# Performance work log

Measured on AMD Instinct MI355X. Metric: run time of the kernel, lower is better.

Reference implementation:

```python
"""Hybrid bidirectional encoder block (one layer) applied to two request groups that share the same weights.

Block (sandwich-normalised, adaLN-conditioned, two sub-layers):
  token-mixing sub-layer: u = RMSNorm(h)*(1+scale1)+shift1 ; one combined input projection u @ w_in whose
    columns are split into [q | k | v | B | C | x_in | gate_attn | gate_conv];
    branch A: GQA (32 q heads, 8 kv heads, head_dim 128) with per-head RMS-normalised q/k and 2-D axial rotary
      (first 64 rotary dims <- row t // GRID_W, last 64 <- column t % GRID_W), bidirectional, swept in 128-query blocks;
    branch B: short gated conv y = B * dwconv3(C * x_in) (centred width-3 depthwise conv);
    merge: sigmoid(gate_attn) * A + sigmoid(gate_conv) * B  (both D_MODEL wide), then one output projection w_o;
    h += gate1 * RMSNorm_post(out)
  channel sub-layer: u2 = RMSNorm(h)*(1+scale2)+shift2 ; z = dwconv3(u2 @ w_up) ; SwiGLU ; @ w_down ;
    h += gate2 * RMSNorm_post(.)
  (shift, scale, gate) x 2 come from silu(c) @ w_ada + b_ada per sequence.

Inputs:  x_prompt (BATCH, SEQ, D_MODEL), x_sample (DEC_BATCH, DEC_SEQ, D_MODEL),
         c_prompt (BATCH, D_MODEL), c_sample (DEC_BATCH, D_MODEL), weights stacked over DEPTH.
Outputs: (y_prompt (BATCH, SEQ, D_MODEL), y_sample (DEC_BATCH, DEC_SEQ, D_MODEL)).
"""
import jax, jax.numpy as jnp
from jax import lax
import numpy as np

D_MODEL = 4096
BATCH = 8
SEQ = 2048
DEPTH = 1
DEC_BATCH = 1
DEC_SEQ = 8192

HEAD_DIM = 128
N_HEADS = D_MODEL // HEAD_DIM
N_KV_HEADS = N_HEADS // 4
GQA_GROUP = N_HEADS // N_KV_HEADS
Q_DIM = N_HEADS * HEAD_DIM
KV_DIM = N_KV_HEADS * HEAD_DIM
CONV_DIM = D_MODEL
CONV_WIDTH = 3
D_FF = 11008
GRID_W = 64
Q_BLOCK = 128
ROPE_THETA = 10000.0
AXIAL_DIM = HEAD_DIM // 2
NORM_EPS = 1e-6
IN_SIZES = [Q_DIM, KV_DIM, KV_DIM, CONV_DIM, CONV_DIM, CONV_DIM, D_MODEL, D_MODEL]
IN_COLS = int(sum(IN_SIZES))
IN_SPLITS = [int(v) for v in np.cumsum(IN_SIZES)[:-1]]


def rmsnorm(x, g):
    xf = x.astype(jnp.float32)
    y = xf * lax.rsqrt(jnp.mean(xf * xf, axis=-1, keepdims=True) + NORM_EPS)
    return (y * g.astype(jnp.float32)).astype(x.dtype)


def dwconv3(x, w, b):
    xp = jnp.pad(x, ((0, 0), (1, 1), (0, 0)))
    return xp[:, :-2] * w[0] + xp[:, 1:-1] * w[1] + xp[:, 2:] * w[2] + b


def axial_angles(seq_len, dtype):
    n_rows = seq_len // GRID_W
    rows = jnp.repeat(jnp.arange(n_rows, dtype=jnp.int32), GRID_W)
    cols = jnp.arange(seq_len, dtype=jnp.int32) - rows * GRID_W
    inv_freq = ROPE_THETA ** (-jnp.arange(0, AXIAL_DIM, 2, dtype=jnp.float32) / AXIAL_DIM)
    ang_r = rows.astype(jnp.float32)[:, None] * inv_freq[None, :]
    ang_c = cols.astype(jnp.float32)[:, None] * inv_freq[None, :]
    f = lambda a: (jnp.cos(a)[:, None, :].astype(dtype), jnp.sin(a)[:, None, :].astype(dtype))
    return f(ang_r), f(ang_c)


def rope_half(x, cos, sin):
    h = x.shape[-1] // 2
    x1, x2 = x[..., :h], x[..., h:]
    return jnp.concatenate([x1 * cos - x2 * sin, x2 * cos + x1 * sin], axis=-1)


def axial_rope(x, rc, cc):
    return jnp.concatenate([rope_half(x[..., :AXIAL_DIM], *rc), rope_half(x[..., AXIAL_DIM:], *cc)], axis=-1)


def block_attention(q, k, v):
    b, s = q.shape[0], q.shape[1]
    nb = s // Q_BLOCK
    qb = q.reshape(b, nb, Q_BLOCK, N_KV_HEADS, GQA_GROUP, HEAD_DIM).transpose(1, 0, 2, 3, 4, 5)
    scale = HEAD_DIM ** -0.5

    def one_block(q_blk):
        sc = jnp.einsum('bqkgd,bskd->bkgqs', q_blk, k).astype(jnp.float32) * scale
        p = jax.nn.softmax(sc, axis=-1).astype(v.dtype)
        return jnp.einsum('bkgqs,bskd->bqkgd', p, v)

    out = lax.map(one_block, qb)
    return out.transpose(1, 0, 2, 3, 4, 5).reshape(b, s, Q_DIM)


def encoder_layer(h, c, w_ada, b_ada, g_mix_pre, w_in, g_q, g_k, conv_w, conv_b, w_o, g_mix_post,
                  g_ffn_pre, w_up, ffn_conv_w, ffn_conv_b, w_down, g_ffn_post):
    b, s, _ = h.shape
    mod = jnp.einsum('bd,de->be', jax.nn.silu(c), w_ada) + b_ada
    sh1, sc1, gt1, sh2, sc2, gt2 = jnp.split(mod[:, None, :], 6, axis=-1)

    u = rmsnorm(h, g_mix_pre) * (1 + sc1) + sh1
    proj = jnp.einsum('bsd,de->bse', u, w_in)
    q, k, v, gb, gc, xin, ga_attn, ga_conv = jnp.split(proj, IN_SPLITS, axis=-1)
    q = rmsnorm(q.reshape(b, s, N_HEADS, HEAD_DIM), g_q)
    k = rmsnorm(k.reshape(b, s, N_KV_HEADS, HEAD_DIM), g_k)
    v = v.reshape(b, s, N_KV_HEADS, HEAD_DIM)
    rc, cc = axial_angles(s, h.dtype)
    q = axial_rope(q, rc, cc)
    k = axial_rope(k, rc, cc)
    attn = block_attention(q, k, v)
    conv = gb * dwconv3(gc * xin, conv_w, conv_b)
    merged = jax.nn.sigmoid(ga_attn) * attn + jax.nn.sigmoid(ga_conv) * conv
    out = jnp.einsum('bsd,de->bse', merged, w_o)
    h = h + gt1 * rmsnorm(out, g_mix_post)

    u2 = rmsnorm(h, g_ffn_pre) * (1 + sc2) + sh2
    z = dwconv3(jnp.einsum('bsd,df->bsf', u2, w_up), ffn_conv_w, ffn_conv_b)
    za, zb = jnp.split(z, 2, axis=-1)
    y = jnp.einsum('bsf,fd->bsd', jax.nn.silu(za) * zb, w_down)
    h = h + gt2 * rmsnorm(y, g_ffn_post)
    return h


def setup_inputs(seed: int = 0) -> dict:
    key = jax.random.key(seed)
    ks = jax.random.split(key, 20)
    nrm = lambda k, shape, s: jax.random.normal(k, shape, jnp.float32) * s
    gain = lambda k, shape: 1.0 + 0.05 * jax.random.normal(k, shape, jnp.float32)
    return {
        'x_prompt': nrm(ks[0], (BATCH, SEQ, D_MODEL), 1.0),
        'x_sample': nrm(ks[1], (DEC_BATCH, DEC_SEQ, D_MODEL), 1.0),
        'c_prompt': nrm(ks[2], (BATCH, D_MODEL), 1.0),
        'c_sample': nrm(ks[3], (DEC_BATCH, D_MODEL), 1.0),
        'w_ada': nrm(ks[4], (DEPTH, D_MODEL, 6 * D_MODEL), D_MODEL ** -0.5),
        'b_ada': nrm(ks[5], (DEPTH, 6 * D_MODEL), 0.02),
        'g_mix_pre': gain(ks[6], (DEPTH, D_MODEL)),
        'w_in': nrm(ks[7], (DEPTH, D_MODEL, IN_COLS), D_MODEL ** -0.5),
        'g_q': gain(ks[8], (DEPTH, HEAD_DIM)),
        'g_k': gain(ks[9], (DEPTH, HEAD_DIM)),
        'conv_w': nrm(ks[10], (DEPTH, CONV_WIDTH, CONV_DIM), CONV_WIDTH ** -0.5),
        'conv_b': nrm(ks[11], (DEPTH, CONV_DIM), 0.02),
        'w_o': nrm(ks[12], (DEPTH, D_MODEL, D_MODEL), D_MODEL ** -0.5),
        'g_mix_post': gain(ks[13], (DEPTH, D_MODEL)),
        'g_ffn_pre': gain(ks[14], (DEPTH, D_MODEL)),
        'w_up': nrm(ks[15], (DEPTH, D_MODEL, 2 * D_FF), D_MODEL ** -0.5),
        'ffn_conv_w': nrm(ks[16], (DEPTH, CONV_WIDTH, 2 * D_FF), CONV_WIDTH ** -0.5),
        'ffn_conv_b': nrm(ks[17], (DEPTH, 2 * D_FF), 0.02),
        'w_down': nrm(ks[18], (DEPTH, D_FF, D_MODEL), D_FF ** -0.5),
        'g_ffn_post': gain(ks[19], (DEPTH, D_MODEL)),
    }


def reference(x_prompt, x_sample, c_prompt, c_sample, w_ada, b_ada, g_mix_pre, w_in, g_q, g_k,
              conv_w, conv_b, w_o, g_mix_post, g_ffn_pre, w_up, ffn_conv_w, ffn_conv_b, w_down,
              g_ffn_post):
    hp = x_prompt
    hs = x_sample
    for l in range(DEPTH):
        p = (w_ada[l], b_ada[l], g_mix_pre[l], w_in[l], g_q[l], g_k[l], conv_w[l], conv_b[l], w_o[l],
             g_mix_post[l], g_ffn_pre[l], w_up[l], ffn_conv_w[l], ffn_conv_b[l], w_down[l], g_ffn_post[l])
        hp = encoder_layer(hp, c_prompt, *p)
        hs = encoder_layer(hs, c_sample, *p)
    y_prompt = hp
    y_sample = hs
    return (y_prompt, y_sample)
```

## Files before the change

kernel.hip:

```cpp
#include <hip/hip_runtime.h>
#include <cstdio>
#include <cstdint>
#include <type_traits>

#ifndef MK_PER_PHASE
#define MK_PER_PHASE 0
#endif

#define GAS __attribute__((address_space(1)))
#define LAS __attribute__((address_space(3)))
typedef unsigned short bf16;
typedef short bf16x8 __attribute__((ext_vector_type(8)));
typedef short s16x4 __attribute__((ext_vector_type(4)));
typedef float f32x4 __attribute__((ext_vector_type(4)));
typedef float f32x16 __attribute__((ext_vector_type(16)));
typedef unsigned u32x4 __attribute__((ext_vector_type(4)));
typedef unsigned u32x2 __attribute__((ext_vector_type(2)));
typedef int i32x4 __attribute__((ext_vector_type(4)));

constexpr int DM = 4096, MP = 16384, MS = 8192, MROWS = MP + MS;
constexpr int SEQP = 2048, SEQS = 8192, NSEQ = 9;
constexpr int NIN = 26624, NUP = 22016, DFF = 11008, KVD = 1024;
constexpr int NINA = 8192, NINB = 18432;
#ifndef UP_T8
// ... 703 lines not shown
#define FW_DPP(v, ctrl) __int_as_float(__builtin_amdgcn_update_dpp(0, __float_as_int(v), (ctrl), 0xf, 0xf, true))
#pragma unroll
    for (int e = 0; e < 4; ++e) { float own = x[e], pr;
        pr = FW_DPP(own, 0xB1); own = (lane & 1) ? pr - own : own + pr;
        pr = FW_DPP(own, 0x4E); own = (lane & 2) ? pr - own : own + pr;
        { const float up = FW_DPP(own, 0x104), dn = FW_DPP(own, 0x114); own = (lane & 4) ? dn - own : own + up; }
        { const float up = FW_DPP(own, 0x108), dn = FW_DPP(own, 0x118); own = (lane & 8) ? dn - own : own + up; }
        x[e] = own; }
#undef FW_DPP
    return x;
}
__device__ __forceinline__ void amax_item_h(bool QKP, const float* W, int N, int k0, int nlog0, int nphys0, unsigned* camax, int lane) {
    const float* src = W + (size_t)k0 * N + nlog0 + lane; float v[64];
#pragma unroll
    for (int i = 0; i < 64; ++i) v[i] = src[(size_t)i * N];
    fwht64(v); float m = 0.f;
#pragma unroll
    for (int i = 0; i < 64; ++i) m = fmaxf(m, fabsf(v[i]));
    (void)__hip_atomic_fetch_max(camax + nphys0 + (QKP ? qk_perm6(lane) : lane), __float_as_uint(m), __ATOMIC_RELAXED, __HIP_MEMORY_SCOPE_AGENT);
}
__device__ __forceinline__ void transpose_item_i8_h(bool QKP, const float* W, int K, int N, signed char* W8, int k0, int nlog0, int nphys0, const unsigned* camax, float* swp, int lane) {
    const float* src = W + (size_t)k0 * N + nlog0 + lane; float v[64];
#pragma unroll
    for (int i = 0; i < 64; ++i) v[i] = src[(size_t)i * N];
    fwht64(v);
    const int np = nphys0 + (QKP ? qk_perm6(lane) : lane); const float amax = AMX_SAFETY * __uint_as_float(camax[np]), inv = amax > 0.f ? 127.0f / amax : 0.f;
    GAS u32x4* dst = (GAS u32x4*)(W8 + (size_t)np * K + k0);
#pragma unroll
    for (int q = 0; q < 4; ++q) { u32x4 o; o.x = pack_q8s<true>(v[16 * q], v[16 * q + 1], v[16 * q + 2], v[16 * q + 3], inv); o.y = pack_q8s<true>(v[16 * q + 4], v[16 * q + 5], v[16 * q + 6], v[16 * q + 7], inv);
        o.z = pack_q8s<true>(v[16 * q + 8], v[16 * q + 9], v[16 * q + 10], v[16 * q + 11], inv); o.w = pack_q8s<true>(v[16 * q + 12], v[16 * q + 13], v[16 * q + 14], v[16 * q + 15], inv); dst[q] = o; }
    if (k0 == 0) swp[np] = amax * (1.0f / (127.0f * 64.0f));
}

__device__ __forceinline__ void transpose_item_i8_h2(bool QKP, const float* W, int K, int N, signed char* W8, int k0, int nlog0, int nphys0, const unsigned* camax, float* swp, int lane) {
    const float* src = W + (size_t)k0 * N + nlog0 + lane; float va[64], vb[64];
#pragma unroll
    for (int i = 0; i < 64; ++i) va[i] = src[(size_t)i * N];
#pragma unroll
    for (int i = 0; i < 64; ++i) vb[i] = src[(size_t)(64 + i) * N];
    fwht64(va); fwht64(vb);
    const int np = nphys0 + (QKP ? qk_perm6(lane) : lane); const float amax = AMX_SAFETY * __uint_as_float(camax[np]), inv = amax > 0.f ? 127.0f / amax : 0.f;
    GAS u32x4* dst = (GAS u32x4*)(W8 + (size_t)np * K + k0);
#pragma unroll
    for (int q = 0; q < 4; ++q) { u32x4 o; o.x = pack_q8s<true>(va[16 * q], va[16 * q + 1], va[16 * q + 2], va[16 * q + 3], inv); o.y = pack_q8s<true>(va[16 * q + 4], va[16 * q + 5], va[16 * q + 6], va[16 * q + 7], inv);
        o.z = pack_q8s<true>(va[16 * q + 8], va[16 * q + 9], va[16 * q + 10], va[16 * q + 11], inv); o.w = pack_q8s<true>(va[16 * q + 12], va[16 * q + 13], va[16 * q + 14], va[16 * q + 15], inv); dst[q] = o; }
#pragma unroll
    for (int q = 0; q < 4; ++q) { u32x4 o; o.x = pack_q8s<true>(vb[16 * q], vb[16 * q + 1], vb[16 * q + 2], vb[16 * q + 3], inv); o.y = pack_q8s<true>(vb[16 * q + 4], vb[16 * q + 5], vb[16 * q + 6], vb[16 * q + 7], inv);
        o.z = pack_q8s<true>(vb[16 * q + 8], vb[16 * q + 9], vb[16 * q + 10], vb[16 * q + 11], inv); o.w = pack_q8s<true>(vb[16 * q + 12], vb[16 * q + 13], vb[16 * q + 14], vb[16 * q + 15], inv); dst[4 + q] = o; }
    if (k0 == 0) swp[np] = amax * (1.0f / (127.0f * 64.0f));
}

__device__ __forceinline__ void sincos_d(double a, double& s, double& c) {
    const double TWO_PI_HI = 6.283185307179586, TWO_PI_LO = 2.4492935982947064e-16;
    const double k = __builtin_rint(a * 0.15915494309189535);
    double r = __builtin_fma(-k, TWO_PI_HI, a); r = __builtin_fma(-k, TWO_PI_LO, r);
    const double q = r * 0.25, z = q * q;
    double sp = -1.0 / 1307674368000.0; sp = sp * z + 1.0 / 6227020800.0; sp = sp * z - 1.0 / 39916800.0; sp = sp * z + 1.0 / 362880.0; sp = sp * z - 1.0 / 5040.0; sp = sp * z + 1.0 / 120.0; sp = sp * z - 1.0 / 6.0; sp = sp * z + 1.0;
    double cp = 1.0 / 20922789888000.0; cp = cp * z - 1.0 / 87178291200.0; cp = cp * z + 1.0 / 479001600.0; cp = cp * z - 1.0 / 3628800.0; cp = cp * z + 1.0 / 40320.0; cp = cp * z - 1.0 / 720.0; cp = cp * z + 1.0 / 24.0; cp = cp * z - 0.5; cp = cp * z + 1.0;
    double s1 = q * sp, c1 = cp;
    double s2 = 2.0 * s1 * c1, c2 = 1.0 - 2.0 * s1 * s1;
    s = 2.0 * s2 * c2; c = 1.0 - 2.0 * s2 * s2;
}

__device__ __forceinline__ void phase0(LAS unsigned char* lds_) {
    const ArgsP ap = kargs(); Frame F = make_frame(lds_);
    unsigned char* ws = ap->ws;
    { const int idx = blockIdx.x * 512 + F.tid;
      if (idx < 4096) { const int pos = idx >> 5, f = idx & 31; double inv = 1.0; for (int i = 0; i < f; ++i) inv *= 0.7498942093324558;
          double s, c; sincos_d((double)pos * inv, s, c); float* rope = (float*)(ws + WS_ROPE); rope[idx] = (float)c; rope[4096 + idx] = (float)s; } }
    float* mod = (float*)(ws + WS_MOD);
    {
        LAS float* sc = (LAS float*)(F.lds + F.wave * 6144);
        LAS float* RED = (LAS float*)(F.lds + 49152);
        const int sub = F.lane / 24, c4 = F.lane - 24 * sub; const bool actv = F.lane < 48; const int kw0 = F.wave * 512;
        for (int cb = blockIdx.x; cb < (6 * DM) / 96; cb += F.G) {
            const int n0 = cb * 96;
            f32x4 acc[9];
#pragma unroll
            for (int sq = 0; sq < 9; ++sq) acc[sq] = (f32x4){0.f, 0.f, 0.f, 0.f};
            for (int kc = 0; kc < 512; kc += 128) {
                for (int idx = F.lane; idx < 128 * 9; idx += 64) { const int k = idx / 9, sq = idx - 9 * k; const float c = sq < 8 ? ap->cp[sq * DM + kw0 + kc + k] : ap->cs[kw0 + kc + k]; sc[k * 12 + sq] = c / (1.0f + __expf(-c)); }
                LDS_WAIT(); asm volatile("" ::: "memory");
                if (actv) { const float* wp = ap->w_ada + (size_t)(kw0 + kc + sub) * (6 * DM) + n0 + 4 * c4;
#pragma unroll 8
                    for (int it = 0; it < 64; ++it) {
                        const f32x4 w = *(const f32x4*)(wp + (size_t)it * (2 * 6 * DM)); const LAS float* sr = sc + (2 * it + sub) * 12;
                        const f32x4 s0 = *(const LAS f32x4*)sr, s1 = *(const LAS f32x4*)(sr + 4), s2 = *(const LAS f32x4*)(sr + 8);
                        acc[0] += s0[0] * w; acc[1] += s0[1] * w; acc[2] += s0[2] * w; acc[3] += s0[3] * w;
                        acc[4] += s1[0] * w; acc[5] += s1[1] * w; acc[6] += s1[2] * w; acc[7] += s1[3] * w; acc[8] += s2[0] * w; } }
                LDS_WAIT(); asm volatile("" ::: "memory");
            }
            if (actv) {
#pragma unroll
                for (int sq = 0; sq < 9; ++sq) *(LAS f32x4*)(RED + ((F.wave * 2 + sub) * 9 + sq) * 96 + 4 * c4) = acc[sq]; }
            __syncthreads();
            for (int t = F.tid; t < 9 * 96; t += 512) { const int sq = t / 96, c = t - 96 * sq; float sum = ap->b_ada[n0 + c];
#pragma unroll
                for (int p = 0; p < 16; ++p) sum += RED[(p * 9 + sq) * 96 + c];
                mod[(size_t)sq * (6 * DM) + n0 + c] = sum; }
            __syncthreads();
        }
    }
    __syncthreads();
    LAS float* scr = (LAS float*)(F.lds + F.wave * TR_SCR);
    const int gw = F.vcu * 8 + F.wave, NGW = F.G * 8;
    constexpr int I_INA = 64 * (NINA / 64), I_AMX = 64 * (NINB / 64), I_O = 64 * 64;
    unsigned* camax = (unsigned*)(ws + WS_CAMAX);
    for (int it = gw; it < I_INA; it += NGW) { const int nb = NINA / 64, kb = it / nb, nbk = it - kb * nb; transpose_item<false>(ap->w_in, DM, NIN, (bf16*)(ws + WS_WIN), kb * 64, inA_logical(nbk * 64), nbk * 64, scr, F.lane); }
    if (T8 < NT_UP) for (int it = (gw + 1536) % NGW; it < 64 * (NT_UP - T8) * 4; it += NGW) { const int nb = (NT_UP - T8) * 4, kb = it / nb, np0 = T8 * 256 + (it - kb * nb) * 64; transpose_item<false>(ap->w_up, DM, NUP, (bf16*)(ws + WS_WUP), kb * 64, up_logical(np0), np0, scr, F.lane); }
    if (T8 > 0) { unsigned* camax2 = (unsigned*)(ws + WS_CAMAX2);
        for (int it = (gw + 1536) % NGW; it < (64 / AMX_STRIDE) * T8 * 4; it += NGW) { const int nb = T8 * 4, kb = (it / nb) * AMX_STRIDE, np0 = (it - (it / nb) * nb) * 64; if (UP_ROT) amax_item_h(false, ap->w_up, NUP, kb * 64, up_logical(np0), np0, camax2, F.lane); else amax_item(false, ap->w_up, NUP, kb * 64, up_logical(np0), np0, camax2, F.lane); } }
    for (int it = gw; it < I_O; it += NGW) { const int kb = it >> 6, nbk = it & 63; transpose_item<false>(ap->w_o, DM, DM, (bf16*)(ws + WS_WO), kb * 64, nbk * 64, nbk * 64, scr, F.lane); }
    { unsigned* camax3 = (unsigned*)(ws + WS_CAMAX3);
        for (int it = (gw + 512) % NGW; it < ((DFF / 64 + AMX_STRIDE - 1) / AMX_STRIDE) * 64; it += NGW) { const int kb = (it >> 6) * AMX_STRIDE, nbk = it & 63; amax_item_h(false, ap->w_down, DM, kb * 64, nbk * 64, nbk * 64, camax3, F.lane); } }
    for (int it = gw; it < I_AMX / AMX_STRIDE; it += NGW) { const int nb = NINB / 64, kb = (it / nb) * AMX_STRIDE, nbk = it - (it / nb) * nb;
        amax_item_h(nbk < 80, ap->w_in, NIN, kb * 64, inB_logical(nbk * 64), nbk * 64, camax, F.lane); }
}

__device__ __forceinline__ void tail_copy_wdown(LAS unsigned char* lds_, int nwg) {
    const ArgsP ap = kargs(); Frame F = make_frame(lds_);
    const int G = F.G, extra = nwg % G, bx = blockIdx.x;
    if (extra == 0 || bx < extra) return;
    const int nb = G - extra, gw = (bx - extra) * 8 + F.wave, NGW = nb * 8;
    LAS float* scr = (LAS float*)(F.lds + F.wave * TR_SCR);
    for (int it = gw; it < (DFF / 64) * 64; it += NGW) { const int kb = it >> 6, nbk = it & 63; transpose_item_i8_h(false, ap->w_down, DFF, DM, (signed char*)(ap->ws + WS_WDN), kb * 64, nbk * 64, nbk * 64, (const unsigned*)(ap->ws + WS_CAMAX3), (float*)(ap->ws + WS_SWD), F.lane); }
}

__device__ __forceinline__ void v8t_pass(LAS unsigned char* lds_) {
    const ArgsP ap = kargs(); Frame F = make_frame(lds_);
    const bf16* V = (const bf16*)(ap->ws + WS_V); unsigned char* V8T = ap->ws + WS_V8T;
    LAS unsigned char* T = F.lds + F.wave * TR_SCR;
    const int gw = F.vcu * 8 + F.wave, NGW = F.G * 8;
    for (int it = gw; it < 8 * (MROWS / 64); it += NGW) {
        const int kvh = it & 7, tile = it >> 3;
        const bf16* src = V + (size_t)tile * 64 * KVD + kvh * 128 + (F.lane & 15) * 8;
#pragma unroll 4
        for (int ps = 0; ps < 16; ++ps) {
            const int kap = 4 * ps + (F.lane >> 4);
            const u32x4 w = *(const u32x4*)(src + (size_t)kap * KVD);
            const int pos = 32 * ((kap >> 2) & 1) + 16 * (kap >> 5) + (kap & 3) + 4 * ((kap & 31) >> 3);
            const int lo = att::cvt4_fp8(att::bflo(w.x), att::bfhi(w.x), att::bflo(w.y), att::bfhi(w.y)), hi4 = att::cvt4_fp8(att::bflo(w.z), att::bfhi(w.z), att::bflo(w.w), att::bfhi(w.w));
            LAS unsigned char* t = T + ((F.lane & 15) * 8) * 80 + pos;
            t[0] = (unsigned char)lo; t[80] = (unsigned char)(lo >> 8); t[160] = (unsigned char)(lo >> 16); t[240] = (unsigned char)(lo >> 24);
            t[320] = (unsigned char)hi4; t[400] = (unsigned char)(hi4 >> 8); t[480] = (unsigned char)(hi4 >> 16); t[560] = (unsigned char)(hi4 >> 24);
        }
        LDS_WAIT(); asm volatile("" ::: "memory");
        unsigned char* dst = V8T + (size_t)(kvh * (MROWS / 64) + tile) * 8192;
#pragma unroll
        for (int q = 0; q < 8; ++q) { const int id = q * 64 + F.lane; *(u32x4*)(dst + id * 16) = *(const LAS u32x4*)(T + (id >> 2) * 80 + (id & 3) * 16); }
        LDS_WAIT(); asm volatile("" ::: "memory");
    }
}

__device__ __forceinline__ void phase_rows_u(LAS unsigned char* lds_) {
    const ArgsP ap = kargs(); Frame F = make_frame(lds_);
    const int gw = F.vcu * 8 + F.wave, NGW = F.G * 8; const float* mod = (const float*)(ap->ws + WS_MOD); bf16* U = (bf16*)(ap->ws + WS_U);
    unsigned char* U8 = (unsigned char*)ap->out + OUT_U8; float* SU = (float*)(ap->ws + WS_SU);
    {
        LAS float* scr = (LAS float*)(F.lds + F.wave * TR_SCR); const unsigned* camax = (const unsigned*)(ap->ws + WS_CAMAX); float* swp = (float*)(ap->ws + WS_SWP); signed char* W8 = (signed char*)(ap->ws + WS_W8);
        for (int it = gw; it < 32 * (NINB / 64); it += NGW) { const int nb = NINB / 64, kb = it / nb, nbk = it - kb * nb;
            transpose_item_i8_h2(nbk < 80, ap->w_in, DM, NIN, W8, kb * 128, inB_logical(nbk * 64), nbk * 64, camax, swp, F.lane); }        if (T8 > 0) { const unsigned* camax2 = (const unsigned*)(ap->ws + WS_CAMAX2); float* swpu = (float*)(ap->ws + WS_SWPU); signed char* W8U = (signed char*)(ap->ws + WS_WUP);
            for (int it = (gw + 1024) % NGW; it < (UP_ROT ? 32 : 64) * T8 * 4; it += NGW) { const int nb = T8 * 4, kb = it / nb, np0 = (it - kb * nb) * 64; if (UP_ROT) transpose_item_i8_h2(false, ap->w_up, DM, NUP, W8U, kb * 128, up_logical(np0), np0, camax2, swpu, F.lane); else transpose_item_i8(false, ap->w_up, DM, NUP, W8U, kb * 64, up_logical(np0), np0, camax2, swpu, scr, F.lane); } }
    }
    for (int m = gw; m < MROWS; m += NGW) {
        const f32x4* xr = (const f32x4*)xrow(ap->xp, ap->xs, m) + F.lane; const float* md = mod + (size_t)seq_of(m) * (6 * DM);
        f32x4 v[16]; float s = 0.f;
#pragma unroll
        for (int j = 0; j < 16; ++j) { v[j] = xr[64 * j]; s += (v[j][0] * v[j][0] + v[j][1] * v[j][1]) + (v[j][2] * v[j][2] + v[j][3] * v[j][3]); }
        const float rstd = 1.0f / sqrtf(wave_sum(s) * (1.0f / DM) + NORM_EPS); float am = 0.f;
#pragma unroll
        for (int j = 0; j < 16; ++j) { const int ch = 4 * (F.lane + 64 * j);
            const f32x4 g = *(const f32x4*)(ap->g_mix_pre + ch), sh = *(const f32x4*)(md + ch), scl = *(const f32x4*)(md + DM + ch);
            const f32x4 u = (v[j] * rstd) * g * (1.0f + scl) + sh;
            u32x2 w; w.x = pk2(u[0], u[1]); w.y = pk2(u[2], u[3]); *(u32x2*)(U + (size_t)m * DM + ch) = w;
            const f32x4 r = fwht64_row(u, F.lane); v[j] = r;
            am = fmaxf(fmaxf(am, fmaxf(fabsf(r[0]), fabsf(r[1]))), fmaxf(fabsf(r[2]), fabsf(r[3]))); }
#pragma unroll
        for (int o = 1; o < 64; o <<= 1) am = fmaxf(am, __shfl_xor(am, o));
        const float inv = am > 0.f ? 127.0f / am : 0.f;
        if (F.lane == 0) SU[m] = am * (1.0f / 127.0f);
#pragma unroll
        for (int j = 0; j < 16; ++j) *(unsigned*)(U8 + (size_t)m * DM + 4 * (F.lane + 64 * j)) = pack_q8s<false>(v[j][0], v[j][1], v[j][2], v[j][3], inv);
    }
}

__device__ __forceinline__ void hadamard_frags(bf16x8 (&HA)[8], int lane) {
    const int fr = lane & 15, fq = lane >> 4;
#pragma unroll
    for (int mi = 0; mi < 4; ++mi)
#pragma unroll
        for (int ks = 0; ks < 2; ++ks) { bf16x8 a;
#pragma unroll
            for (int i = 0; i < 8; ++i) a[i] = (short)((__builtin_popcount((16 * mi + fr) & (32 * ks + 8 * fq + i)) & 1) ? 0xBF80 : 0x3F80);
            HA[2 * mi + ks] = a; }
}
__device__ __forceinline__ void hadamard_rows_mfma(f32x4 (&C)[16], const bf16x8 (&HA)[8], LAS unsigned char* buf, int lane) {
    const int fr = lane & 15, fq = lane >> 4;
    bf16x8 B[8];
#pragma unroll
    for (int nj = 0; nj < 4; ++nj)
#pragma unroll
        for (int ks = 0; ks < 2; ++ks) B[2 * nj + ks] = *(const LAS bf16x8*)(buf + (16 * nj + fr) * 144 + (32 * ks + 8 * fq) * 2);
#pragma unroll
    for (int mi = 0; mi < 4; ++mi)
#pragma unroll
        for (int nj = 0; nj < 4; ++nj) { f32x4 c = {0.f, 0.f, 0.f, 0.f};
            c = __builtin_amdgcn_mfma_f32_16x16x32_bf16(HA[2 * mi], B[2 * nj], c, 0, 0, 0); c = __builtin_amdgcn_mfma_f32_16x16x32_bf16(HA[2 * mi + 1], B[2 * nj + 1], c, 0, 0, 0);
            C[4 * mi + nj] = c; }
}
__device__ __forceinline__ void phase_rows_mid(LAS unsigned char* lds_) {
    const ArgsP ap = kargs(); Frame F = make_frame(lds_);
    const float* mod = (const float*)(ap->ws + WS_MOD); bf16* U = (bf16*)(ap->ws + WS_U); const bf16* OUT = (const bf16*)(ap->ws + WS_OUT);
    unsigned char* U28 = ap->ws + WS_U28; float* SU2 = (float*)(ap->ws + WS_SU2);
    LAS f32x4* VL = (LAS f32x4*)F.lds;
    LAS unsigned char* hb = F.lds + 49152 + F.wave * 9216;
    bf16x8 HA[8]; hadamard_frags(HA, F.lane);
    const int NSTEP = (MROWS / 8 + F.G - 1) / F.G;
    int cur = -1;
    f32x4 xv[16];
    { const int mf = F.vcu * NSTEP * 8 + F.wave; if (mf < MROWS) { const f32x4* xr0 = (const f32x4*)xrow(ap->xp, ap->xs, mf) + F.lane;
#pragma unroll
        for (int j = 0; j < 16; ++j) xv[j] = xr0[64 * j]; } }
    for (int i = 0; i < NSTEP; ++i) {
        const int m0 = (F.vcu * NSTEP + i) * 8; if (m0 >= MROWS) break;
        const int m = m0 + F.wave, sq = seq_of(m0), mnx = (i + 1 < NSTEP && m0 + 8 < MROWS) ? m + 8 : m;
        if (sq != cur) {
            __syncthreads();
            const f32x4* md4 = (const f32x4*)(mod + (size_t)sq * (6 * DM)); const f32x4* gpo = (const f32x4*)ap->g_mix_post; const f32x4* gfp = (const f32x4*)ap->g_ffn_pre;
            for (int c = F.tid; c < 1024; c += 512) { VL[c] = md4[2 * 1024 + c] * gpo[c]; VL[1024 + c] = gfp[c] * (1.0f + md4[4 * 1024 + c]); VL[2048 + c] = md4[3 * 1024 + c]; }
            __syncthreads(); cur = sq;
        }
        f32x4 h[16]; float s = 0.f;
#pragma unroll
        for (int j = 0; j < 16; ++j) { const u32x2 w = *(const u32x2*)(OUT + (size_t)m * DM + 4 * (F.lane + 64 * j)); h[j] = (f32x4){bflo(w.x), bfhi(w.x), bflo(w.y), bfhi(w.y)};
            s += (h[j][0] * h[j][0] + h[j][1] * h[j][1]) + (h[j][2] * h[j][2] + h[j][3] * h[j][3]); }
        const float rstd1 = 1.0f / sqrtf(wave_sum(s) * (1.0f / DM) + NORM_EPS);
        float s2 = 0.f;
#pragma unroll
        for (int j = 0; j < 16; ++j) { const int c = F.lane + 64 * j;
            h[j] = xv[j] + VL[c] * (h[j] * rstd1);
            { u32x2 hw; hw.x = pk2(h[j][0], h[j][1]); hw.y = pk2(h[j][2], h[j][3]); *(u32x2*)(U + (size_t)m * DM + 4 * c) = hw; }
            s2 += (h[j][0] * h[j][0] + h[j][1] * h[j][1]) + (h[j][2] * h[j][2] + h[j][3] * h[j][3]); }
        { const f32x4* xrn = (const f32x4*)xrow(ap->xp, ap->xs, mnx) + F.lane;
#pragma unroll
          for (int j = 0; j < 16; ++j) xv[j] = xrn[64 * j]; }
        const float rstd2 = 1.0f / sqrtf(wave_sum(s2) * (1.0f / DM) + NORM_EPS); float am = 0.f;
#pragma unroll
        for (int j = 0; j < 16; ++j) { const int c = F.lane + 64 * j;
            const f32x4 u = (h[j] * rstd2) * VL[1024 + c] + VL[2048 + c];
            u32x2 w; w.x = pk2(u[0], u[1]); w.y = pk2(u[2], u[3]);
            *(LAS u32x2*)(hb + (4 * j + (F.lane >> 4)) * 144 + (F.lane & 15) * 8) = w; }
        LDS_WAIT();
        f32x4 C[16]; hadamard_rows_mfma(C, HA, hb, F.lane);
#pragma unroll
        for (int t = 0; t < 16; ++t) am = fmaxf(fmaxf(am, fmaxf(fabsf(C[t][0]), fabsf(C[t][1]))), fmaxf(fabsf(C[t][2]), fabsf(C[t][3])));
#pragma unroll
        for (int o = 1; o < 64; o <<= 1) am = fmaxf(am, __shfl_xor(am, o));
        const float inv = am > 0.f ? 127.0f / am : 0.f;
        if (F.lane == 0) SU2[m] = am * (1.0f / 127.0f);
        LDS_WAIT();
#pragma unroll
        for (int mi = 0; mi < 4; ++mi)
#pragma unroll
            for (int nj = 0; nj < 4; ++nj) { const f32x4 c = C[4 * mi + nj];
                *(LAS unsigned*)(hb + (16 * nj + (F.lane & 15)) * 64 + 16 * mi + 4 * (F.lane >> 4)) = pack_q8s<false>(c[0], c[1], c[2], c[3], inv); }
        LDS_WAIT();
#pragma unroll
        for (int q = 0; q < 4; ++q) *(u32x4*)(U28 + (size_t)m * DM + q * 1024 + F.lane * 16) = *(const LAS u32x4*)(hb + q * 1024 + F.lane * 16);
        LDS_WAIT();
    }
    __syncthreads();
}

__device__ __forceinline__ void phase_fixup(LAS unsigned char* lds_) {
    const ArgsP ap = kargs(); Frame F = make_frame(lds_);
    const int gw = F.vcu * 8 + F.wave, NGW = F.G * 8; const float* SB = (const float*)(ap->ws + WS_SB); bf16* ACT = (bf16*)(ap->ws + WS_ACT);
    constexpr int NCB = 22, NSTRIP = MROWS / 128;
    for (int it = gw; it < NSTRIP * 2 * NCB; it += NGW) {
        const int cb = it % NCB, sl = it / NCB, strip = sl >> 1, last = sl & 1, f0 = cb * 512 + F.lane * 8;
        if (f0 >= DFF) continue;
        const int row = strip * 128 + (last ? 127 : 0), seqlen = row < MP ? SEQP : SEQS, t = row < MP ? (row & (SEQP - 1)) : (row - MP);
        const bool has_nb = last ? (t != seqlen - 1) : (t != 0);
        const int pc = 256 * (f0 >> 7) + (f0 & 127);
        const float* part = SB + ((size_t)strip * 4 + (last ? 3 : 2)) * NUP + pc;
        const float* nb = SB + ((size_t)(last ? strip + 1 : strip - 1) * 4 + (last ? 0 : 1)) * NUP + pc;
        const float* wrow = ap->ffn_conv_w + (last ? 2 * NUP : 0);
        float ov[8];
#pragma unroll
        for (int h = 0; h < 2; ++h) {
            const f32x4 pa = *(const f32x4*)(part + 4 * h), pb = *(const f32x4*)(part + 128 + 4 * h);
            f32x4 na = (f32x4){0.f, 0.f, 0.f, 0.f}, nbv = na;
            if (has_nb) { na = *(const f32x4*)(nb + 4 * h); nbv = *(const f32x4*)(nb + 128 + 4 * h); }
            const f32x4 wa = *(const f32x4*)(wrow + f0 + 4 * h), wb = *(const f32x4*)(wrow + DFF + f0 + 4 * h);
            const f32x4 za = pa + wa * na, zb = pb + wb * nbv;
#pragma unroll
            for (int e = 0; e < 4; ++e) ov[4 * h + e] = za[e] * __builtin_amdgcn_rcpf(1.0f + __builtin_amdgcn_exp2f(-1.4426950408889634f * za[e])) * zb[e];
        }
        u32x4 w; w.x = pk2(ov[0], ov[1]); w.y = pk2(ov[2], ov[3]); w.z = pk2(ov[4], ov[5]); w.w = pk2(ov[6], ov[7]);
        *(u32x4*)(ACT + (size_t)row * DFF + f0) = w;
    }
}

__device__ __forceinline__ void phase_actq(LAS unsigned char* lds_) {
    const ArgsP ap = kargs(); Frame F = make_frame(lds_);
    const int gw = F.vcu * 8 + F.wave, NGW = F.G * 8; const bf16* ACT = (const bf16*)(ap->ws + WS_ACT); unsigned char* A8 = ap->ws + WS_ACT8; float* SA = (float*)(ap->ws + WS_SA);
    constexpr int NBLK = DFF / 64;
    bf16x8 HA[8]; hadamard_frags(HA, F.lane);
    LAS unsigned char* hb = F.lds + F.wave * 4096;
    const int fr = F.lane & 15, fq = F.lane >> 4;
    bf16x8 BB[24];
#define AQ_LOADB(ROW, CH) do { _Pragma("unroll") for (int nj = 0; nj < 4; ++nj) { int blk = 64 * (CH) + 16 * nj + fr; blk = blk < NBLK ? blk : NBLK - 1; \
        _Pragma("unroll") for (int ks = 0; ks < 2; ++ks) BB[8 * (CH) + 2 * nj + ks] = *(const bf16x8*)((ROW) + blk * 64 + 32 * ks + 8 * fq); } } while (0)
#define AQ_MMA(CH) do { _Pragma("unroll") for (int mi = 0; mi < 4; ++mi) _Pragma("unroll") for (int nj = 0; nj < 4; ++nj) { f32x4 c = {0.f, 0.f, 0.f, 0.f}; \
        c = __builtin_amdgcn_mfma_f32_16x16x32_bf16(HA[2 * mi], BB[8 * (CH) + 2 * nj], c, 0, 0, 0); c = __builtin_amdgcn_mfma_f32_16x16x32_bf16(HA[2 * mi + 1], BB[8 * (CH) + 2 * nj + 1], c, 0, 0, 0); C[4 * mi + nj] = c; } } while (0)
    if (gw < MROWS) { const bf16* row0 = ACT + (size_t)gw * DFF; AQ_LOADB(row0, 0); AQ_LOADB(row0, 1); AQ_LOADB(row0, 2); }
    for (int m = gw; m < MROWS; m += NGW) {
        const bf16* rown = ACT + (size_t)((m + NGW < MROWS) ? m + NGW : m) * DFF;
        float am = 0.f;
#pragma unroll
        for (int ch = 0; ch < 3; ++ch) { f32x4 C[16]; AQ_MMA(ch);
#pragma unroll
            for (int t = 0; t < 16; ++t) am = fmaxf(fmaxf(am, fmaxf(fabsf(C[t][0]), fabsf(C[t][1]))), fmaxf(fabsf(C[t][2]), fabsf(C[t][3]))); }
#pragma unroll
        for (int o = 1; o < 64; o <<= 1) am = fmaxf(am, __shfl_xor(am, o));
        const float inv = am > 0.f ? 127.0f / am : 0.f;
        if (F.lane == 0) SA[m] = am * (1.0f / 127.0f);
#pragma unroll
        for (int ch = 0; ch < 3; ++ch) { f32x4 C[16]; AQ_MMA(ch);
#pragma unroll
            for (int mi = 0; mi < 4; ++mi)
#pragma unroll
                for (int nj = 0; nj < 4; ++nj) { const f32x4 c = C[4 * mi + nj];
                    *(LAS unsigned*)(hb + (16 * nj + fr) * 64 + 16 * mi + 4 * fq) = pack_q8s<false>(c[0], c[1], c[2], c[3], inv); }
            AQ_LOADB(rown, ch);
            LDS_WAIT();
            const int nbytes = (ch < 2 ? 64 : NBLK - 128) * 64;
#pragma unroll
            for (int q = 0; q < 4; ++q) { const int off = q * 1024 + F.lane * 16; if (off < nbytes) *(u32x4*)(A8 + (size_t)m * DFF + ch * 4096 + off) = *(const LAS u32x4*)(hb + off); }
            LDS_WAIT();
        }
    }
#undef AQ_LOADB
#undef AQ_MMA
}

__device__ __forceinline__ void phase_rows_final(LAS unsigned char* lds_) {
    const ArgsP ap = kargs(); Frame F = make_frame(lds_);
    const float* mod = (const float*)(ap->ws + WS_MOD); const bf16* Y = (const bf16*)(ap->ws + WS_Y); const bf16* H1 = (const bf16*)(ap->ws + WS_U);
    LAS f32x4* VL = (LAS f32x4*)F.lds;
    const int NSTEP = (MROWS / 8 + F.G - 1) / F.G;
    int cur = -1;
    u32x2 yw[16], hw[16];
    { const int mf = F.vcu * NSTEP * 8 + F.wave; if (mf < MROWS) {
#pragma unroll
        for (int j = 0; j < 16; ++j) { yw[j] = *(const u32x2*)(Y + (size_t)mf * DM + 4 * (F.lane + 64 * j)); hw[j] = *(const u32x2*)(H1 + (size_t)mf * DM + 4 * (F.lane + 64 * j)); } } }
    for (int i = 0; i < NSTEP; ++i) {
        const int m0 = (F.vcu * NSTEP + i) * 8; if (m0 >= MROWS) break;
        const int m = m0 + F.wave, sq = seq_of(m0), mnx = (i + 1 < NSTEP && m0 + 8 < MROWS) ? m + 8 : m;
        if (sq != cur) {
            __syncthreads();
            const f32x4* md4 = (const f32x4*)(mod + (size_t)sq * (6 * DM)); const f32x4* gpo = (const f32x4*)ap->g_ffn_post;
            for (int c = F.tid; c < 1024; c += 512) VL[c] = md4[5 * 1024 + c] * gpo[c];
// ... 128 lines not shown
```

Before: 8.220 ms.

## Rewrite pre-norm row phase to use MFMA Hadamard, LDS modulation cache and prefetch

The pre-mix RMSNorm/modulation row phase now uses the same structure as the mid phase. It caches the per-sequence gain*(1+scale) and shift vectors in LDS, prefetches the next row into registers, and computes the 64-point Hadamard rotation with bf16 MFMA instead of a shuffle-based FWHT. It then repacks the int8 output through LDS for coalesced 16-byte stores. The aim is to cut VALU/shuffle work and redundant global loads of the modulation vectors. In exchange it adds block barriers and rounds the Hadamard input to bf16, which may change quantisation slightly.

```diff
diff --git a/kernel.hip b/kernel.hip
--- a/kernel.hip
+++ b/kernel.hip
@@ -879,6 +879,30 @@
     }
 }
 
+__device__ __forceinline__ void hadamard_frags(bf16x8 (&HA)[8], int lane) {
+    const int fr = lane & 15, fq = lane >> 4;
+#pragma unroll
+    for (int mi = 0; mi < 4; ++mi)
+#pragma unroll
+        for (int ks = 0; ks < 2; ++ks) { bf16x8 a;
+#pragma unroll
+            for (int i = 0; i < 8; ++i) a[i] = (short)((__builtin_popcount((16 * mi + fr) & (32 * ks + 8 * fq + i)) & 1) ? 0xBF80 : 0x3F80);
+            HA[2 * mi + ks] = a; }
+}
+__device__ __forceinline__ void hadamard_rows_mfma(f32x4 (&C)[16], const bf16x8 (&HA)[8], LAS unsigned char* buf, int lane) {
+    const int fr = lane & 15, fq = lane >> 4;
+    bf16x8 B[8];
+#pragma unroll
+    for (int nj = 0; nj < 4; ++nj)
+#pragma unroll
+        for (int ks = 0; ks < 2; ++ks) B[2 * nj + ks] = *(const LAS bf16x8*)(buf + (16 * nj + fr) * 144 + (32 * ks + 8 * fq) * 2);
+#pragma unroll
+    for (int mi = 0; mi < 4; ++mi)
+#pragma unroll
+        for (int nj = 0; nj < 4; ++nj) { f32x4 c = {0.f, 0.f, 0.f, 0.f};
+            c = __builtin_amdgcn_mfma_f32_16x16x32_bf16(HA[2 * mi], B[2 * nj], c, 0, 0, 0); c = __builtin_amdgcn_mfma_f32_16x16x32_bf16(HA[2 * mi + 1], B[2 * nj + 1], c, 0, 0, 0);
+            C[4 * mi + nj] = c; }
+}
 __device__ __forceinline__ void phase_rows_u(LAS unsigned char* lds_) {
     const ArgsP ap = kargs(); Frame F = make_frame(lds_);
     const int gw = F.vcu * 8 + F.wave, NGW = F.G * 8; const float* mod = (const float*)(ap->ws + WS_MOD); bf16* U = (bf16*)(ap->ws + WS_U);
@@ -889,52 +913,59 @@
             transpose_item_i8_h2(nbk < 80, ap->w_in, DM, NIN, W8, kb * 128, inB_logical(nbk * 64), nbk * 64, camax, swp, F.lane); }        if (T8 > 0) { const unsigned* camax2 = (const unsigned*)(ap->ws + WS_CAMAX2); float* swpu = (float*)(ap->ws + WS_SWPU); signed char* W8U = (signed char*)(ap->ws + WS_WUP);
             for (int it = (gw + 1024) % NGW; it < (UP_ROT ? 32 : 64) * T8 * 4; it += NGW) { const int nb = T8 * 4, kb = it / nb, np0 = (it - kb * nb) * 64; if (UP_ROT) transpose_item_i8_h2(false, ap->w_up, DM, NUP, W8U, kb * 128, up_logical(np0), np0, camax2, swpu, F.lane); else transpose_item_i8(false, ap->w_up, DM, NUP, W8U, kb * 64, up_logical(np0), np0, camax2, swpu, scr, F.lane); } }
     }
-    for (int m = gw; m < MROWS; m += NGW) {
-        const f32x4* xr = (const f32x4*)xrow(ap->xp, ap->xs, m) + F.lane; const float* md = mod + (size_t)seq_of(m) * (6 * DM);
+    __syncthreads();
+    LAS f32x4* VL = (LAS f32x4*)F.lds; LAS unsigned char* hb = F.lds + 32768 + F.wave * 9216;
+    bf16x8 HA[8]; hadamard_frags(HA, F.lane);
+    const int NSTEP = (MROWS / 8 + F.G - 1) / F.G;
+    int cur = -1;
+    f32x4 xv[16];
+    { const int mf = F.vcu * NSTEP * 8 + F.wave; if (mf < MROWS) { const f32x4* xr0 = (const f32x4*)xrow(ap->xp, ap->xs, mf) + F.lane;
+#pragma unroll
+        for (int j = 0; j < 16; ++j) xv[j] = xr0[64 * j]; } }
+    for (int i = 0; i < NSTEP; ++i) {
+        const int m0 = (F.vcu * NSTEP + i) * 8; if (m0 >= MROWS) break;
+        const int m = m0 + F.wave, sq = seq_of(m0), mnx = (i + 1 < NSTEP && m0 + 8 < MROWS) ? m + 8 : m;
+        if (sq != cur) {
+            __syncthreads();
+            const f32x4* md4 = (const f32x4*)(mod + (size_t)sq * (6 * DM)); const f32x4* gpr = (const f32x4*)ap->g_mix_pre;
+            for (int c = F.tid; c < 1024; c += 512) { VL[c] = gpr[c] * (1.0f + md4[1024 + c]); VL[1024 + c] = md4[c]; }
+            __syncthreads(); cur = sq;
+        }
         f32x4 v[16]; float s = 0.f;
 #pragma unroll
-        for (int j = 0; j < 16; ++j) { v[j] = xr[64 * j]; s += (v[j][0] * v[j][0] + v[j][1] * v[j][1]) + (v[j][2] * v[j][2] + v[j][3] * v[j][3]); }
+        for (int j = 0; j < 16; ++j) { v[j] = xv[j]; s += (v[j][0] * v[j][0] + v[j][1] * v[j][1]) + (v[j][2] * v[j][2] + v[j][3] * v[j][3]); }
+        { const f32x4* xrn = (const f32x4*)xrow(ap->xp, ap->xs, mnx) + F.lane;
+#pragma unroll
+          for (int j = 0; j < 16; ++j) xv[j] = xrn[64 * j]; }
         const float rstd = 1.0f / sqrtf(wave_sum(s) * (1.0f / DM) + NORM_EPS); float am = 0.f;
 #pragma unroll
-        for (int j = 0; j < 16; ++j) { const int ch = 4 * (F.lane + 64 * j);
-            const f32x4 g = *(const f32x4*)(ap->g_mix_pre + ch), sh = *(const f32x4*)(md + ch), scl = *(const f32x4*)(md + DM + ch);
-            const f32x4 u = (v[j] * rstd) * g * (1.0f + scl) + sh;
-            u32x2 w; w.x = pk2(u[0], u[1]); w.y = pk2(u[2], u[3]); *(u32x2*)(U + (size_t)m * DM + ch) = w;
-            const f32x4 r = fwht64_row(u, F.lane); v[j] = r;
-            am = fmaxf(fmaxf(am, fmaxf(fabsf(r[0]), fabsf(r[1]))), fmaxf(fabsf(r[2]), fabsf(r[3]))); }
+        for (int j = 0; j < 16; ++j) { const int c = F.lane + 64 * j;
+            const f32x4 u = (v[j] * rstd) * VL[c] + VL[1024 + c];
+            u32x2 w; w.x = pk2(u[0], u[1]); w.y = pk2(u[2], u[3]);
+            *(u32x2*)(U + (size_t)m * DM + 4 * c) = w;
+            *(LAS u32x2*)(hb + (4 * j + (F.lane >> 4)) * 144 + (F.lane & 15) * 8) = w; }
+        LDS_WAIT();
+        f32x4 C[16]; hadamard_rows_mfma(C, HA, hb, F.lane);
+#pragma unroll
+        for (int t = 0; t < 16; ++t) am = fmaxf(fmaxf(am, fmaxf(fabsf(C[t][0]), fabsf(C[t][1]))), fmaxf(fabsf(C[t][2]), fabsf(C[t][3])));
 #pragma unroll
         for (int o = 1; o < 64; o <<= 1) am = fmaxf(am, __shfl_xor(am, o));
         const float inv = am > 0.f ? 127.0f / am : 0.f;
         if (F.lane == 0) SU[m] = am * (1.0f / 127.0f);
-#pragma unroll
-        for (int j = 0; j < 16; ++j) *(unsigned*)(U8 + (size_t)m * DM + 4 * (F.lane + 64 * j)) = pack_q8s<false>(v[j][0], v[j][1], v[j][2], v[j][3], inv);
-    }
-}
-
-__device__ __forceinline__ void hadamard_frags(bf16x8 (&HA)[8], int lane) {
-    const int fr = lane & 15, fq = lane >> 4;
-#pragma unroll
-    for (int mi = 0; mi < 4; ++mi)
-#pragma unroll
-        for (int ks = 0; ks < 2; ++ks) { bf16x8 a;
-#pragma unroll
-            for (int i = 0; i < 8; ++i) a[i] = (short)((__builtin_popcount((16 * mi + fr) & (32 * ks + 8 * fq + i)) & 1) ? 0xBF80 : 0x3F80);
-            HA[2 * mi + ks] = a; }
-}
-__device__ __forceinline__ void hadamard_rows_mfma(f32x4 (&C)[16], const bf16x8 (&HA)[8], LAS unsigned char* buf, int lane) {
-    const int fr = lane & 15, fq = lane >> 4;
-    bf16x8 B[8];
-#pragma unroll
-    for (int nj = 0; nj < 4; ++nj)
-#pragma unroll
-        for (int ks = 0; ks < 2; ++ks) B[2 * nj + ks] = *(const LAS bf16x8*)(buf + (16 * nj + fr) * 144 + (32 * ks + 8 * fq) * 2);
-#pragma unroll
-    for (int mi = 0; mi < 4; ++mi)
-#pragma unroll
-        for (int nj = 0; nj < 4; ++nj) { f32x4 c = {0.f, 0.f, 0.f, 0.f};
-            c = __builtin_amdgcn_mfma_f32_16x16x32_bf16(HA[2 * mi], B[2 * nj], c, 0, 0, 0); c = __builtin_amdgcn_mfma_f32_16x16x32_bf16(HA[2 * mi + 1], B[2 * nj + 1], c, 0, 0, 0);
-            C[4 * mi + nj] = c; }
-}
+        LDS_WAIT();
+#pragma unroll
+        for (int mi = 0; mi < 4; ++mi)
+#pragma unroll
+            for (int nj = 0; nj < 4; ++nj) { const f32x4 c = C[4 * mi + nj];
+                *(LAS unsigned*)(hb + (16 * nj + (F.lane & 15)) * 64 + 16 * mi + 4 * (F.lane >> 4)) = pack_q8s<false>(c[0], c[1], c[2], c[3], inv); }
+        LDS_WAIT();
+#pragma unroll
+        for (int q = 0; q < 4; ++q) *(u32x4*)(U8 + (size_t)m * DM + q * 1024 + F.lane * 16) = *(const LAS u32x4*)(hb + q * 1024 + F.lane * 16);
+        LDS_WAIT();
+    }
+    __syncthreads();
+}
+
 __device__ __forceinline__ void phase_rows_mid(LAS unsigned char* lds_) {
     const ArgsP ap = kargs(); Frame F = make_frame(lds_);
     const float* mod = (const float*)(ap->ws + WS_MOD); bf16* U = (bf16*)(ap->ws + WS_U); const bf16* OUT = (const bf16*)(ap->ws + WS_OUT);
```

Measured after the change: 8.177 ms. Within noise of the previous version (-0.5%).
